# Kernel optimization log

Measured on AMD Instinct MI355X. Metric: run time of the kernel, lower is better.

The kernel has to match this reference:

```python
"""Hybrid bidirectional encoder layer: parallel MLA + bidirectional retention branches merged by
per-channel sigmoid gates, then a squared-ReLU MLP, both sub-layers with sandwich RMSNorm.

Inputs : x_prompt (BATCH, SEQ, D_MODEL), x_sample (DEC_BATCH, DEC_SEQ, D_MODEL), shared weights
         (every weight carries a leading DEPTH axis).
Outputs: (y_prompt (BATCH, SEQ, D_MODEL), y_sample (DEC_BATCH, DEC_SEQ, D_MODEL)).
"""
import jax, jax.numpy as jnp
from jax import lax
import numpy as np

D_MODEL = 1024
BATCH = 32
SEQ = 2048
DEPTH = 1
DEC_BATCH = 4
DEC_SEQ = 8192

MLA_HEADS = 8
Q_LORA = 256
KV_LORA = 128
NOPE_DIM = 64
ROPE_DIM = 32
MLA_V_DIM = 64
Q_BLOCK = 128
RET_HEADS = 8
RET_QK_DIM = 64
RET_V_DIM = 128
CHUNK = 128
D_FF = 4 * D_MODEL
ROPE_THETA = 10000.0
EPS = 1e-6

SPLITS = (Q_LORA, KV_LORA, ROPE_DIM,
          RET_HEADS * RET_QK_DIM, RET_HEADS * RET_QK_DIM,
          RET_HEADS * RET_V_DIM, RET_HEADS * RET_V_DIM,
          D_MODEL, D_MODEL)
D_IN = sum(SPLITS)


def rms_norm(x, g=None):
    xf = x.astype(jnp.float32)
    y = xf * lax.rsqrt(jnp.mean(xf * xf, axis=-1, keepdims=True) + EPS)
    if g is not None:
        y = y * g.astype(jnp.float32)
    return y.astype(x.dtype)


def rope_tables(seq, dim):
    inv = 1.0 / (ROPE_THETA ** (jnp.arange(0, dim, 2, dtype=jnp.float32) / dim))
    ang = jnp.arange(seq, dtype=jnp.float32)[:, None] * inv[None, :]
    return jnp.cos(ang), jnp.sin(ang)


def apply_rope(x, cos, sin):
    half = x.shape[-1] // 2
    x1 = x[..., :half].astype(jnp.float32)
    x2 = x[..., half:].astype(jnp.float32)
    return jnp.concatenate([x1 * cos - x2 * sin, x1 * sin + x2 * cos], axis=-1).astype(x.dtype)


def mla_attention(q_nope, q_rope, k_nope, k_rope, v):
    """Bidirectional softmax attention swept over 128-query blocks.
    q_nope/k_nope (B,S,H,Dn), q_rope (B,S,H,Dr), k_rope (B,S,Dr) shared by heads, v (B,S,H,Dv)."""
    B, S, H, _ = q_nope.shape
    nb = S // Q_BLOCK
    scale = (NOPE_DIM + ROPE_DIM) ** -0.5

    def block(args):
        qn, qr = args
        s = (jnp.einsum('bqhd,bkhd->bhqk', qn, k_nope)
             + jnp.einsum('bqhd,bkd->bhqk', qr, k_rope))
        p = jax.nn.softmax(s.astype(jnp.float32) * scale, axis=-1).astype(v.dtype)
        return jnp.einsum('bhqk,bkhd->bqhd', p, v)

    qn_b = q_nope.reshape(B, nb, Q_BLOCK, H, NOPE_DIM).transpose(1, 0, 2, 3, 4)
    qr_b = q_rope.reshape(B, nb, Q_BLOCK, H, ROPE_DIM).transpose(1, 0, 2, 3, 4)
    out = lax.map(block, (qn_b, qr_b))
    return out.transpose(1, 0, 2, 3, 4).reshape(B, S, H * MLA_V_DIM)


def retention_dir(q, k, v, log_gamma, inclusive):
    """One-direction chunkwise-recurrent retention with per-head decay gamma = exp(log_gamma).
    q,k (B,H,S,Dk), v (B,H,S,Dv). Position i attends keys j<=i (inclusive) or j<i with weight gamma^(i-j)."""
    B, H, S, Dk = q.shape
    Dv = v.shape[-1]
    n = S // CHUNK
    lg = log_gamma.astype(jnp.float32)
    idx = jnp.arange(CHUNK, dtype=jnp.float32)
    diff = idx[:, None] - idx[None, :]
    mask = (diff >= 0) if inclusive else (diff > 0)
    intra = jnp.where(mask[None], jnp.exp(lg[:, None, None] * jnp.maximum(diff, 0.0)[None]), 0.0)
    q_dec = jnp.exp(lg[:, None] * (idx[None, :] + 1.0))
    k_dec = jnp.exp(lg[:, None] * (CHUNK - 1.0 - idx[None, :]))
    chunk_dec = jnp.exp(lg * CHUNK)

    qc = q.reshape(B, H, n, CHUNK, Dk)
    kc = k.reshape(B, H, n, CHUNK, Dk)
    vc = v.reshape(B, H, n, CHUNK, Dv)

    s = jnp.einsum('bhnid,bhnjd->bhnij', qc, kc) * intra[:, None]
    o_intra = jnp.einsum('bhnij,bhnjv->bhniv', s, vc)

    kv = jnp.einsum('bhnjd,bhnjv->nbhdv', kc * k_dec[:, None, :, None], vc).astype(jnp.float32)

    def step(state, kv_n):
        return state * chunk_dec[None, :, None, None] + kv_n, state

    _, states = lax.scan(step, jnp.zeros((B, H, Dk, Dv), jnp.float32), kv)
    o_cross = jnp.einsum('bhnid,nbhdv->bhniv', qc * q_dec[:, None, :, None], states)
    return (o_intra + o_cross).reshape(B, H, S, Dv).astype(v.dtype)


def mixer(h, w_in, g_q_norm, w_q_up, g_kv_norm, w_kv_up, w_branch_a,
          ret_log_decay_fwd, ret_log_decay_bwd, w_branch_b, w_out):
    B, S, _ = h.shape
    offsets = np.cumsum(np.array(SPLITS))[:-1].tolist()
    c_q, c_kv, k_r, rq, rk, rv, rg, ga, gb = jnp.split(h @ w_in, offsets, axis=-1)

    cos_m, sin_m = rope_tables(S, ROPE_DIM)
    q = (rms_norm(c_q, g_q_norm) @ w_q_up).reshape(B, S, MLA_HEADS, NOPE_DIM + ROPE_DIM)
    q_nope, q_rope = q[..., :NOPE_DIM], q[..., NOPE_DIM:]
    q_rope = apply_rope(q_rope, cos_m[:, None, :], sin_m[:, None, :])
    kv = (rms_norm(c_kv, g_kv_norm) @ w_kv_up).reshape(B, S, MLA_HEADS, NOPE_DIM + MLA_V_DIM)
    k_nope, v_a = kv[..., :NOPE_DIM], kv[..., NOPE_DIM:]
    k_rope = apply_rope(k_r, cos_m, sin_m)
    a = mla_attention(q_nope, q_rope, k_nope, k_rope, v_a) @ w_branch_a

    cos_r, sin_r = rope_tables(S, RET_QK_DIM)
    rq = apply_rope(rq.reshape(B, S, RET_HEADS, RET_QK_DIM), cos_r[:, None, :], sin_r[:, None, :])
    rk = apply_rope(rk.reshape(B, S, RET_HEADS, RET_QK_DIM), cos_r[:, None, :], sin_r[:, None, :])
    rq = rq.transpose(0, 2, 1, 3)
    rk = (rk * (RET_QK_DIM ** -0.5)).transpose(0, 2, 1, 3)
    rv = rv.reshape(B, S, RET_HEADS, RET_V_DIM).transpose(0, 2, 1, 3)
    o_f = retention_dir(rq, rk, rv, ret_log_decay_fwd, True)
    o_b = jnp.flip(retention_dir(jnp.flip(rq, 2), jnp.flip(rk, 2), jnp.flip(rv, 2),
                                 ret_log_decay_bwd, False), 2)
    o = rms_norm((o_f + o_b).transpose(0, 2, 1, 3))
    o = o.reshape(B, S, RET_HEADS * RET_V_DIM) * jax.nn.silu(rg)
    b = o @ w_branch_b

    merged = jax.nn.sigmoid(ga) * a + jax.nn.sigmoid(gb) * b
    return merged @ w_out


def trunk(x, g_pre_mix, w_in, g_q_norm, w_q_up, g_kv_norm, w_kv_up, w_branch_a,
          ret_log_decay_fwd, ret_log_decay_bwd, w_branch_b, w_out, g_post_mix,
          g_pre_mlp, w_up, w_down, g_post_mlp):
    for l in range(DEPTH):
        h = rms_norm(x, g_pre_mix[l])
        m = mixer(h, w_in[l], g_q_norm[l], w_q_up[l], g_kv_norm[l], w_kv_up[l], w_branch_a[l],
                  ret_log_decay_fwd[l], ret_log_decay_bwd[l], w_branch_b[l], w_out[l])
        x = x + rms_norm(m, g_post_mix[l])
        h = rms_norm(x, g_pre_mlp[l])
        u = jnp.square(jax.nn.relu(h @ w_up[l]))
        x = x + rms_norm(u @ w_down[l], g_post_mlp[l])
    return x


def setup_inputs(seed: int = 0) -> dict:
    key = jax.random.key(seed)
    ks = jax.random.split(key, 24)

    def w(k, fan_in, fan_out):
        return jax.random.normal(k, (DEPTH, fan_in, fan_out), jnp.float32) * fan_in ** -0.5

    def gain(k, dim):
        return 1.0 + 0.05 * jax.random.normal(k, (DEPTH, dim), jnp.float32)

    base = jnp.log1p(-jnp.exp2(-5.0 - jnp.arange(RET_HEADS, dtype=jnp.float32)))
    dec_f = base[None] * (1.0 + 0.05 * jax.random.normal(ks[20], (DEPTH, RET_HEADS), jnp.float32))
    dec_b = base[None] * (1.0 + 0.05 * jax.random.normal(ks[21], (DEPTH, RET_HEADS), jnp.float32))
    return {
        "x_prompt": jax.random.normal(ks[0], (BATCH, SEQ, D_MODEL), jnp.float32),
        "x_sample": jax.random.normal(ks[1], (DEC_BATCH, DEC_SEQ, D_MODEL), jnp.float32),
        "g_pre_mix": gain(ks[2], D_MODEL),
        "w_in": w(ks[3], D_MODEL, D_IN),
        "g_q_norm": gain(ks[4], Q_LORA),
        "w_q_up": w(ks[5], Q_LORA, MLA_HEADS * (NOPE_DIM + ROPE_DIM)),
        "g_kv_norm": gain(ks[6], KV_LORA),
        "w_kv_up": w(ks[7], KV_LORA, MLA_HEADS * (NOPE_DIM + MLA_V_DIM)),
        "w_branch_a": w(ks[8], MLA_HEADS * MLA_V_DIM, D_MODEL),
        "ret_log_decay_fwd": dec_f,
        "ret_log_decay_bwd": dec_b,
        "w_branch_b": w(ks[9], RET_HEADS * RET_V_DIM, D_MODEL),
        "w_out": w(ks[10], D_MODEL, D_MODEL),
        "g_post_mix": gain(ks[11], D_MODEL),
        "g_pre_mlp": gain(ks[12], D_MODEL),
        "w_up": w(ks[13], D_MODEL, D_FF),
        "w_down": w(ks[14], D_FF, D_MODEL),
        "g_post_mlp": gain(ks[15], D_MODEL),
    }


def reference(x_prompt, x_sample, g_pre_mix, w_in, g_q_norm, w_q_up, g_kv_norm, w_kv_up,
              w_branch_a, ret_log_decay_fwd, ret_log_decay_bwd, w_branch_b, w_out, g_post_mix,
              g_pre_mlp, w_up, w_down, g_post_mlp):
    y_prompt = trunk(x_prompt, g_pre_mix, w_in, g_q_norm, w_q_up, g_kv_norm, w_kv_up, w_branch_a,
                     ret_log_decay_fwd, ret_log_decay_bwd, w_branch_b, w_out, g_post_mix,
                     g_pre_mlp, w_up, w_down, g_post_mlp)
    y_sample = trunk(x_sample, g_pre_mix, w_in, g_q_norm, w_q_up, g_kv_norm, w_kv_up, w_branch_a,
                     ret_log_decay_fwd, ret_log_decay_bwd, w_branch_b, w_out, g_post_mix,
                     g_pre_mlp, w_up, w_down, g_post_mlp)
    return (y_prompt, y_sample)
```

## Files before the change

kernel.hip:

```cpp
#include <hip/hip_runtime.h>
#include <hip/hip_cooperative_groups.h>
#include <cstdio>
#include <cstdint>
namespace cg = cooperative_groups;

#define LAS __attribute__((address_space(3)))
typedef unsigned short bf16_t;
typedef short bf16x8 __attribute__((ext_vector_type(8)));
typedef float f32x4 __attribute__((ext_vector_type(4)));
typedef float f32x16 __attribute__((ext_vector_type(16)));
typedef unsigned u32x4 __attribute__((ext_vector_type(4)));
typedef unsigned u32x2 __attribute__((ext_vector_type(2)));

namespace pg8 {
constexpr int BM = 256, BK = 64, HALF = 128, HTB = HALF * BK * 2, STAGE_BYTES = 8 * HTB, NXCD = 8, WGM = 8;
__host__ __device__ __forceinline__ int lds_byte(int r, int c) { const int st = (r >> 4) * 2 + (c >> 5), rr = r & 15, cc = c & 31, ob = rr * 64 + cc * 2; return st * 1024 + (ob ^ (((ob >> 9) & 1) << 5)); }
__host__ __device__ __forceinline__ void stage_rc(int b, int& R, int& C) { const int st = b / 1024, sb = b % 1024, swz = sb ^ (((sb >> 9) & 1) << 5); R = (st >> 1) * 16 + swz / 64; C = (st & 1) * 32 + (swz % 64) / 2; }
__host__ __device__ __forceinline__ int perm32(int rho) { const int n = rho >> 4, i = rho & 15; return 8 * (i >> 2) + 4 * n + (i & 3); }

struct Unit { int pm, pn; };
struct Gemm { const bf16_t* A; const bf16_t* Bt; int M, N, K; };

struct StaticOrder {
    int nM, nN, nwg, G, c;
// ... 278 lines not shown
                } else { const float pos = (float)(row & (S - 1)); float sn[4], cs[4];
#pragma unroll
                    for (int j = 0; j < 4; ++j) sincos_rev(pos, invf[j], sn[j], cs[j]);
#pragma unroll
                    for (int bj = 0; bj < 2; ++bj) { const f32x4 x1 = acc[ai][bj][m][0], x2 = acc[ai][bj][m][1]; f32x4 o1, o2;
#pragma unroll
                        for (int j = 0; j < 4; ++j) { o1[j] = (x1[j] * cs[j] - x2[j] * sn[j]) * f; o2[j] = (x1[j] * sn[j] + x2[j] * cs[j]) * f; }
                        *at<u32x4>(QR, 2u * (unsigned)(row * 256 + bj * 128 + wc * 32 + 8 * fq)) = pack8(o1, o2); } } }
    }
};

struct Epi2kv {
    static constexpr bool PERM = true;
    bf16_t *KN, *VT; const float* ssq_kv; int slog; LAS unsigned char* tscr;
    __device__ __forceinline__ void operator()(const AccT& acc, const pg8::Unit& u, int wr, int wc, int fr, int fq) const {
        asm volatile("" : "+v"(fr), "+v"(fq), "+s"(wr), "+s"(wc));
        const int pn = u.pn, S = 1 << slog; const int rowb = u.pm * 256 + wr * 64 + fr;
        if (pn < 2) {
#pragma unroll
            for (int ai = 0; ai < 2; ++ai)
#pragma unroll
                for (int m = 0; m < 4; ++m) { const int row = rowb + ai * 128 + m * 16; const float f = rsqrtf(*at<const float>(ssq_kv, 4u * (unsigned)row) * (1.0f / 128.0f) + EPS);
#pragma unroll
                    for (int bj = 0; bj < 2; ++bj) *at<u32x4>(KN, 2u * (unsigned)(row * 512 + pn * 256 + bj * 128 + wc * 32 + 8 * fq)) = pack8(acc[ai][bj][m][0] * f, acc[ai][bj][m][1] * f); }
        } else {
            LAS unsigned char* tl = tscr + (wr * 4 + wc) * (32 * TS_P); const int lane = fq * 16 + fr, rdv = lane >> 1, rh = lane & 1;
            const int p16 = 8 * ((fr >> 2) & 1) + 4 * (fr >> 3) + (fr & 3);
#pragma unroll
            for (int ai = 0; ai < 2; ++ai)
#pragma unroll
                for (int mp = 0; mp < 2; ++mp) {
                    float f[2];
#pragma unroll
                    for (int mm = 0; mm < 2; ++mm) f[mm] = rsqrtf(*at<const float>(ssq_kv, 4u * (unsigned)(rowb + ai * 128 + (2 * mp + mm) * 16)) * (1.0f / 128.0f) + EPS);
#pragma unroll
                    for (int bj = 0; bj < 2; ++bj) {
#pragma unroll
                        for (int mm = 0; mm < 2; ++mm) { const int p = 16 * mm + p16;
#pragma unroll
                            for (int n = 0; n < 2; ++n)
#pragma unroll
                                for (int j = 0; j < 4; ++j) *(LAS bf16_t*)(tl + (8 * fq + 4 * n + j) * TS_P + 2 * p) = f2bf(acc[ai][bj][2 * mp + mm][n][j] * f[mm]); }
                        const u32x4 q0 = *(const LAS u32x4*)(tl + rdv * TS_P + 32 * rh), q1 = *(const LAS u32x4*)(tl + rdv * TS_P + 32 * rh + 16);
                        const int tokb = u.pm * 256 + ai * 128 + wr * 64 + 32 * mp; const int seq = tokb >> slog, posb = tokb & (S - 1);
                        const int colb = (pn - 2) * 256 + bj * 128 + wc * 32; const int head = colb >> 6, dvh = colb & 63;
                        const unsigned gb = 2u * (unsigned)(((seq * 8 + head) * 64 + dvh + rdv) * S + posb + 16 * rh);
                        *at<u32x4>(VT, gb) = q0; *at<u32x4>(VT, gb + 16u) = q1; } }
        }
    }
};

template <int ACT> struct EpiAct {
    static constexpr bool PERM = true;
    bf16_t* O; int ldc;
    __device__ __forceinline__ void operator()(const AccT& acc, const pg8::Unit& u, int wr, int wc, int fr, int fq) const {
        asm volatile("" : "+v"(fr), "+v"(fq), "+s"(wr), "+s"(wc));
        const int rowb = u.pm * 256 + wr * 64 + fr; int colt = u.pn * 256; unsigned boff = 0u; bool silu = false;
        if (ACT == 1) { const int t = u.pn >> 2; boff = (unsigned)t * (unsigned)(TG * 1024 * 2); colt = (u.pn & 3) * 256; silu = (t == 0); }
#pragma unroll
        for (int ai = 0; ai < 2; ++ai)
#pragma unroll
            for (int m = 0; m < 4; ++m) { const int row = rowb + ai * 128 + m * 16;
#pragma unroll
                for (int bj = 0; bj < 2; ++bj) { f32x4 v[2] = {acc[ai][bj][m][0], acc[ai][bj][m][1]};
#pragma unroll
                    for (int n = 0; n < 2; ++n)
#pragma unroll
                        for (int j = 0; j < 4; ++j) { const float x = v[n][j];
                            if (ACT == 1) { const float sg = sigmoidf_(x); v[n][j] = silu ? x * sg : sg; }
                            else { const float r = fmaxf(x, 0.f); v[n][j] = r * r; } }
                    *at<u32x4>(O, boff + 2u * (unsigned)(row * ldc + colt + bj * 128 + wc * 32 + 8 * fq)) = pack8(v[0], v[1]); } }
    }
};

struct Epi4 {
    static constexpr bool PERM = true;
    const bf16_t* SGA; bf16_t* MA;
    __device__ __forceinline__ void operator()(const AccT& acc, const pg8::Unit& u, int wr, int wc, int fr, int fq) const {
        asm volatile("" : "+v"(fr), "+v"(fq), "+s"(wr), "+s"(wc));
        const int rowb = u.pm * 256 + wr * 64 + fr;
#pragma unroll
        for (int ai = 0; ai < 2; ++ai)
#pragma unroll
            for (int m = 0; m < 4; ++m) { const int row = rowb + ai * 128 + m * 16;
#pragma unroll
                for (int bj = 0; bj < 2; ++bj) { const unsigned off = (unsigned)(row * 1024 + u.pn * 256 + bj * 128 + wc * 32 + 8 * fq);
                    const u32x4 gq = *at<const u32x4>(SGA, 2u * off); const f32x4 a0 = acc[ai][bj][m][0], a1 = acc[ai][bj][m][1];
                    f32x4 o0, o1; o0[0] = a0[0] * bf_lo(gq.x); o0[1] = a0[1] * bf_hi(gq.x); o0[2] = a0[2] * bf_lo(gq.y); o0[3] = a0[3] * bf_hi(gq.y);
                    o1[0] = a1[0] * bf_lo(gq.z); o1[1] = a1[1] * bf_hi(gq.z); o1[2] = a1[2] * bf_lo(gq.w); o1[3] = a1[3] * bf_hi(gq.w);
                    *at<u32x4>(MA, 2u * off) = pack8(o0, o1); } }
    }
};
struct Epi5 {
    static constexpr bool PERM = true;
    const bf16_t* SGB; const bf16_t* MA; bf16_t* MG;
    __device__ __forceinline__ void operator()(const AccT& acc, const pg8::Unit& u, int wr, int wc, int fr, int fq) const {
        asm volatile("" : "+v"(fr), "+v"(fq), "+s"(wr), "+s"(wc));
        const int rowb = u.pm * 256 + wr * 64 + fr;
#pragma unroll
        for (int ai = 0; ai < 2; ++ai)
#pragma unroll
            for (int m = 0; m < 4; ++m) { const int row = rowb + ai * 128 + m * 16;
#pragma unroll
                for (int bj = 0; bj < 2; ++bj) { const unsigned off = (unsigned)(row * 1024 + u.pn * 256 + bj * 128 + wc * 32 + 8 * fq);
                    const u32x4 gq = *at<const u32x4>(SGB, 2u * off); const f32x4 a0 = acc[ai][bj][m][0], a1 = acc[ai][bj][m][1];
                    const u32x4 mq = *at<const u32x4>(MA, 2u * off); f32x4 o0 = (f32x4){bf_lo(mq.x), bf_hi(mq.x), bf_lo(mq.y), bf_hi(mq.y)}, o1 = (f32x4){bf_lo(mq.z), bf_hi(mq.z), bf_lo(mq.w), bf_hi(mq.w)};
                    o0[0] += a0[0] * bf_lo(gq.x); o0[1] += a0[1] * bf_hi(gq.x); o0[2] += a0[2] * bf_lo(gq.y); o0[3] += a0[3] * bf_hi(gq.y);
                    o1[0] += a1[0] * bf_lo(gq.z); o1[1] += a1[1] * bf_hi(gq.z); o1[2] += a1[2] * bf_lo(gq.w); o1[3] += a1[3] * bf_hi(gq.w);
                    *at<u32x4>(MG, 2u * off) = pack8(o0, o1); } }
    }
};
struct EpiF32Ssq {
    static constexpr bool PERM = true;
    bf16_t* O; float* ssq;
    __device__ __forceinline__ void operator()(const AccT& acc, const pg8::Unit& u, int wr, int wc, int fr, int fq) const {
        asm volatile("" : "+v"(fr), "+v"(fq), "+s"(wr), "+s"(wc));
        const int rowb = u.pm * 256 + wr * 64 + fr;
#pragma unroll
        for (int ai = 0; ai < 2; ++ai)
#pragma unroll
            for (int m = 0; m < 4; ++m) { const int row = rowb + ai * 128 + m * 16; float s = 0.f;
#pragma unroll
                for (int bj = 0; bj < 2; ++bj) { const unsigned off = (unsigned)(row * 1024 + u.pn * 256 + bj * 128 + wc * 32 + 8 * fq); const f32x4 v0 = acc[ai][bj][m][0], v1 = acc[ai][bj][m][1];
// ... 13 lines not shown

__device__ __forceinline__ int src_col(int mode, int n, int coff) {
    if (mode == 0) return coff + n;
    if (mode == 1) {
        if (n < 256) return n;
        if (n < 384) return n;
        if (n < 416) { const int c = n - 384; return 384 + 16 * ((c >> 2) & 1) + 4 * (c >> 3) + (c & 3); }
        if (n < 512) return -1;
        if (n < 1536) { const int c = (n - 512) & 511, base = (n < 1024) ? 416 : 928; const int head = c >> 6, w = c & 63; return base + 64 * head + 32 * ((w >> 2) & 1) + 4 * (w >> 3) + (w & 3); }
        return 1440 + (n - 1536);
    }
    if (mode == 2) {
        if (n < 512) return 96 * (n >> 6) + (n & 63);
        const int c = n - 512, head = c >> 5, w = c & 31; return 96 * head + 64 + 16 * ((w >> 2) & 1) + 4 * (w >> 3) + (w & 3);
    }
    if (n < 512) return 128 * (n >> 6) + (n & 63);
    { const int c = n - 512; return 128 * (c >> 6) + 64 + (c & 63); }
}
struct CW { const float* W; int ldw, K, Nout, mode, coff; const float* gk; bf16_t* out; };
__device__ __forceinline__ void convert_item(const CW& c, int it) {
    const int n = it % c.Nout, kb = (it / c.Nout) * 64; const int sc = src_col(c.mode, n, c.coff);
#pragma unroll 2
    for (int sub = 0; sub < 8; ++sub) { const int k0 = kb + 8 * sub;
        float v[8];
#pragma unroll
        for (int e = 0; e < 8; ++e) { float x = (sc >= 0) ? c.W[(size_t)(k0 + e) * c.ldw + sc] : 0.f; if (c.gk) x *= c.gk[k0 + e]; v[e] = x; }
        u32x4 w; w.x = pg8::cvt_pk_bf16(v[0], v[1]); w.y = pg8::cvt_pk_bf16(v[2], v[3]); w.z = pg8::cvt_pk_bf16(v[4], v[5]); w.w = pg8::cvt_pk_bf16(v[6], v[7]);
        *(u32x4*)(c.out + (size_t)n * c.K + k0) = w; }
}

__device__ __forceinline__ float ssq4(const f32x4& v) { return (v[0] * v[0] + v[1] * v[1]) + (v[2] * v[2] + v[3] * v[3]); }
__device__ __forceinline__ u32x2 pk4(const f32x4& y) { u32x2 w; w.x = pg8::cvt_pk_bf16(y[0], y[1]); w.y = pg8::cvt_pk_bf16(y[2], y[3]); return w; }
__device__ __forceinline__ f32x4 unpk4(const u32x2& w) { return (f32x4){bf_lo(w.x), bf_hi(w.x), bf_lo(w.y), bf_hi(w.y)}; }
constexpr int RP_NR = 2;
__device__ __forceinline__ void rowpass0(const float* x, const float* g, bf16_t* HBF, int gw, int ngw, int lane) {
    f32x4 gv[4];
#pragma unroll
    for (int j = 0; j < 4; ++j) gv[j] = ((const f32x4*)g)[64 * j + lane];
    for (int r = gw; r < TG; r += RP_NR * ngw) {
        f32x4 v[RP_NR][4]; int rr[RP_NR];
#pragma unroll
        for (int k = 0; k < RP_NR; ++k) { rr[k] = (r + k * ngw < TG) ? r + k * ngw : r; const f32x4* xr = (const f32x4*)(x + (size_t)rr[k] * DM) + lane;
#pragma unroll
            for (int j = 0; j < 4; ++j) v[k][j] = __builtin_nontemporal_load(xr + 64 * j); }
#pragma unroll
        for (int k = 0; k < RP_NR; ++k) { float s = 0.f;
#pragma unroll
            for (int j = 0; j < 4; ++j) s += ssq4(v[k][j]);
            const float rs = rsqrtf(wave_sum(s) * (1.0f / DM) + EPS); u32x2* o = (u32x2*)(HBF + (size_t)rr[k] * DM) + lane;
#pragma unroll
            for (int j = 0; j < 4; ++j) o[64 * j] = pk4(v[k][j] * rs * gv[j]); }
    }
}
__device__ __forceinline__ void rowpass1(const float* x, const bf16_t* MF, const float* ssq_m, const float* g1, const float* g2, bf16_t* X1, bf16_t* H2, int gw, int ngw, int lane) {
    f32x4 g1v[4], g2v[4];
#pragma unroll
    for (int j = 0; j < 4; ++j) { g1v[j] = ((const f32x4*)g1)[64 * j + lane]; g2v[j] = ((const f32x4*)g2)[64 * j + lane]; }
    for (int r = gw; r < TG; r += RP_NR * ngw) {
        f32x4 v[RP_NR][4]; u32x2 wv[RP_NR][4]; int rr[RP_NR]; float rm[RP_NR];
#pragma unroll
        for (int k = 0; k < RP_NR; ++k) { rr[k] = (r + k * ngw < TG) ? r + k * ngw : r; const f32x4* xr = (const f32x4*)(x + (size_t)rr[k] * DM) + lane; const u32x2* mr = (const u32x2*)(MF + (size_t)rr[k] * DM) + lane;
            rm[k] = ssq_m[rr[k]];
#pragma unroll
            for (int j = 0; j < 4; ++j) { v[k][j] = __builtin_nontemporal_load(xr + 64 * j); wv[k][j] = __builtin_nontemporal_load(mr + 64 * j); } }
#pragma unroll
        for (int k = 0; k < RP_NR; ++k) { const float rmk = rsqrtf(rm[k] * (1.0f / DM) + EPS); float s = 0.f;
#pragma unroll
            for (int j = 0; j < 4; ++j) { v[k][j] = v[k][j] + unpk4(wv[k][j]) * rmk * g1v[j]; s += ssq4(v[k][j]); }
            const float rs = rsqrtf(wave_sum(s) * (1.0f / DM) + EPS);
            u32x2* orow = (u32x2*)(X1 + (size_t)rr[k] * DM) + lane; u32x2* h = (u32x2*)(H2 + (size_t)rr[k] * DM) + lane;
#pragma unroll
            for (int j = 0; j < 4; ++j) { orow[64 * j] = pk4(v[k][j]); h[64 * j] = pk4(v[k][j] * rs * g2v[j]); } }
    }
}
__device__ __forceinline__ void rowpass2(const bf16_t* X1, const bf16_t* DF, const float* ssq_d, const float* g3, float* out, int gw, int ngw, int lane) {
    f32x4 g3v[4];
#pragma unroll
    for (int j = 0; j < 4; ++j) g3v[j] = ((const f32x4*)g3)[64 * j + lane];
    for (int r = gw; r < TG; r += RP_NR * ngw) {
        u32x2 xv[RP_NR][4]; u32x2 wv[RP_NR][4]; int rr[RP_NR]; float rd[RP_NR];
#pragma unroll
        for (int k = 0; k < RP_NR; ++k) { rr[k] = (r + k * ngw < TG) ? r + k * ngw : r; const u32x2* xr = (const u32x2*)(X1 + (size_t)rr[k] * DM) + lane; const u32x2* dr = (const u32x2*)(DF + (size_t)rr[k] * DM) + lane;
            rd[k] = ssq_d[rr[k]];
#pragma unroll
            for (int j = 0; j < 4; ++j) { xv[k][j] = __builtin_nontemporal_load(xr + 64 * j); wv[k][j] = __builtin_nontemporal_load(dr + 64 * j); } }
        asm volatile("" ::: "memory");
#pragma unroll
        for (int k = 0; k < RP_NR; ++k) { const float rdk = rsqrtf(rd[k] * (1.0f / DM) + EPS); f32x4* orow = (f32x4*)(out + (size_t)rr[k] * DM) + lane;
#pragma unroll
            for (int j = 0; j < 4; ++j) __builtin_nontemporal_store(unpk4(xv[k][j]) + unpk4(wv[k][j]) * rdk * g3v[j], orow + 64 * j); }
    }
}

#define LDS_BARRIER() asm volatile("s_waitcnt lgkmcnt(0)\n\ts_barrier" ::: "memory")
__device__ __forceinline__ void gload16_async(u32x4& r, const void* base, unsigned off) { r = *at<const u32x4>(base, off); }
#define VM_WAIT_N(n) asm volatile("s_waitcnt vmcnt(" #n ")" ::: "memory")
constexpr int AT_KP = 208, AT_VP = 144, AT_KB = 64 * AT_KP, AT_VB = 64 * AT_VP, AT_STAGE = AT_KB + AT_VB;
__device__ __forceinline__ void attn_phase(LAS unsigned char* lds, bf16_t* QN, bf16_t* OUT, const bf16_t* QR, const bf16_t* KN, const bf16_t* KR, const bf16_t* VT, int slog, int nseq, int vcu, int G) {
    int tid_ = threadIdx.x; asm volatile("" : "+v"(tid_));
    const int tid = tid_, w = __builtin_amdgcn_readfirstlane(tid >> 6), grp = w >> 2, lane = tid & 63, qi = lane & 31, hi = lane >> 5;
    const int S = 1 << slog, nqb = S >> 8, nunits = nseq * 8 * nqb, ntile = S >> 6;
    const int lk_row = tid >> 3, lk_c = tid & 7;
    const int lr_row = (tid & 255) >> 2, lr_c = tid & 3;
    const int lv_row = tid >> 3, lv_c = tid & 7;
    if (grp == 1) __builtin_amdgcn_s_setprio(1);
    for (int un = vcu; un < nunits; un += G) {
        const int qb = un % nqb, sh = un / nqb, h = sh & 7, seq = sh >> 3;
        const unsigned tokq = (unsigned)(seq * S + qb * 256 + w * 32 + qi);
        bf16x8 Qf[6];
#pragma unroll
        for (int s = 0; s < 4; ++s) Qf[s] = *at<const bf16x8>(QN, 2u * (tokq * 512u + (unsigned)(64 * h + 16 * s + 8 * hi)));
#pragma unroll
        for (int s = 0; s < 2; ++s) Qf[4 + s] = *at<const bf16x8>(QR, 2u * (tokq * 256u + (unsigned)(32 * h + 16 * s + 8 * hi)));
        f32x16 o0, o1, negm, p0, p1;
#pragma unroll
        for (int i = 0; i < 16; ++i) { o0[i] = 0.f; o1[i] = 0.f; negm[i] = 0.f; p0[i] = 0.f; p1[i] = 0.f; }
        float lsum = 0.f;
        const unsigned kn_off = 2u * (unsigned)((seq * S + lk_row) * 512 + 64 * h + 8 * lk_c);
        const unsigned kr_off = 2u * (unsigned)((seq * S + lr_row) * 32 + 8 * lr_c);
        const unsigned vt_off = 2u * (unsigned)(((seq * 8 + h) * 64 + lv_row) * S + 8 * lv_c);
        u32x4 rk = (u32x4){0u, 0u, 0u, 0u}, rr = rk, rv = rk, rk2 = rk, rr2 = rk, rv2 = rk;
        gload16_async(rk, KN, kn_off); gload16_async(rr, KR, kr_off); gload16_async(rv, VT, vt_off);
        VM_WAIT_N(0);
        LDS_BARRIER();
        *(LAS u32x4*)(lds + lk_row * AT_KP + 16 * lk_c) = rk;
// ... 40 lines not shown
            _Pragma("unroll") for (int s2 = 0; s2 < 2; ++s2) { vg[2 * s2] = *(const LAS bf16x8*)(Vs + qi * AT_VP + 64 + 32 * s2 + 16 * hi); vg[2 * s2 + 1] = *(const LAS bf16x8*)(Vs + (32 + qi) * AT_VP + 64 + 32 * s2 + 16 * hi); } \
            _Pragma("unroll") for (int s2 = 0; s2 < 2; ++s2) { o0 = __builtin_amdgcn_mfma_f32_32x32x16_bf16(vf[2 * s2], pf[0][s2], o0, 0, 0, 0); o1 = __builtin_amdgcn_mfma_f32_32x32x16_bf16(vf[2 * s2 + 1], pf[0][s2], o1, 0, 0, 0); } \
            __builtin_amdgcn_sched_barrier(0); \
            _Pragma("unroll") for (int s2 = 0; s2 < 2; ++s2) { o0 = __builtin_amdgcn_mfma_f32_32x32x16_bf16(vg[2 * s2], pf[1][s2], o0, 0, 0, 0); o1 = __builtin_amdgcn_mfma_f32_32x32x16_bf16(vg[2 * s2 + 1], pf[1][s2], o1, 0, 0, 0); } \
        } while (0)
#define AT_FEEDK(TN, RK, RR) do { const int tn_ = (TN); const unsigned tl_ = (unsigned)((tn_ + 2 < ntile) ? tn_ + 2 : ntile - 1); LAS unsigned char* Kn_ = lds + (tn_ & 1) * AT_STAGE; \
            *(LAS u32x4*)(Kn_ + lk_row * AT_KP + 16 * lk_c) = RK; \
            if (tid < 256) *(LAS u32x4*)(Kn_ + lr_row * AT_KP + 128 + 16 * lr_c) = RR; \
            gload16_async(RK, KN, kn_off + tl_ * 65536u); gload16_async(RR, KR, kr_off + tl_ * 4096u); \
            LDS_BARRIER(); } while (0)
#define AT_FEEDV(TN, RV) do { const int tn_ = (TN); const unsigned tl_ = (unsigned)((tn_ + 2 < ntile) ? tn_ + 2 : ntile - 1); LAS unsigned char* Kn_ = lds + (tn_ & 1) * AT_STAGE; \
            *(LAS u32x4*)(Kn_ + AT_KB + lv_row * AT_VP + 16 * lv_c) = RV; \
            gload16_async(RV, VT, vt_off + tl_ * 128u); \
            LDS_BARRIER(); } while (0)
        if (grp == 0) {
            for (int t = 0; t < ntile; t += 2) {
                AT_H1(t); AT_FEEDK(t + 1, rk, rr); AT_H2(t); AT_FEEDV(t + 1, rv);
                AT_H1(t + 1); AT_FEEDK(t + 2, rk2, rr2); AT_H2(t + 1); AT_FEEDV(t + 2, rv2);
            }
            AT_FEEDK(ntile + 1, rk, rr);
        } else {
            AT_FEEDK(1, rk, rr);
            for (int t = 0; t < ntile; t += 2) {
                AT_H1(t); AT_FEEDV(t + 1, rv); AT_H2(t); AT_FEEDK(t + 2, rk2, rr2);
                AT_H1(t + 1); AT_FEEDV(t + 2, rv2); AT_H2(t + 1); AT_FEEDK(t + 3, rk, rr);
            }
        }
#undef AT_FEEDK
#undef AT_FEEDV
#undef AT_H1
#undef AT_H2
        VM_WAIT_N(0);
        lsum += __shfl_xor(lsum, 32);
        const float inv = 1.0f / lsum;
        const unsigned op = 2u * (tokq * 512u + (unsigned)(64 * h + 4 * hi));
#pragma unroll
        for (int g4 = 0; g4 < 4; ++g4) {
            u32x2 a, b;
            a.x = pg8::cvt_pk_bf16(o0[4 * g4 + 0] * inv, o0[4 * g4 + 1] * inv); a.y = pg8::cvt_pk_bf16(o0[4 * g4 + 2] * inv, o0[4 * g4 + 3] * inv);
            b.x = pg8::cvt_pk_bf16(o1[4 * g4 + 0] * inv, o1[4 * g4 + 1] * inv); b.y = pg8::cvt_pk_bf16(o1[4 * g4 + 2] * inv, o1[4 * g4 + 3] * inv);
            *at<u32x2>(OUT, op + 16u * g4) = a; *at<u32x2>(OUT, op + 64u + 16u * g4) = b;
        }
    }
    __builtin_amdgcn_s_setprio(0);
    __syncthreads();
}

constexpr int RA_P = 288;
__device__ __forceinline__ void retA_phase(LAS unsigned char* lds, const bf16_t* RK, const bf16_t* RVT, bf16_t* ST, const float* ldf, const float* ldb, int slog, int nseq, int vcu, int G) {
    int tid_ = threadIdx.x; asm volatile("" : "+v"(tid_));
    const int tid = tid_, w = tid >> 6, lane = tid & 63, r16 = lane & 15, q = lane >> 4;
    const int S = 1 << slog, nch = S >> 7, nunits = nseq * 8 * nch;
    const int var = w >> 2, dvb = (w & 3) * 32;
    const int kq = (w >> 2) * 32 + (lane & 31), key0 = 2 * kq, dseg = ((w & 3) * 2 + (lane >> 5)) * 8;
#define RA_LOAD(UN) do { const int un_ = (UN); const int ch_ = un_ % nch, sh_ = un_ / nch, h_ = sh_ & 7, seq_ = sh_ >> 3; const size_t tokc_ = (size_t)seq_ * S + ch_ * 128; \
        pa = *(const u32x4*)(RK + (tokc_ + key0) * 512 + 64 * h_ + dseg); pb = *(const u32x4*)(RK + (tokc_ + key0 + 1) * 512 + 64 * h_ + dseg); \
        _Pragma("unroll") for (int b2 = 0; b2 < 2; ++b2) _Pragma("unroll") for (int ks = 0; ks < 4; ++ks) \
            pvf[b2][ks] = *(const bf16x8*)(RVT + ((size_t)(seq_ * 8 + h_) * 128 + dvb + 16 * b2 + r16) * S + ch_ * 128 + 32 * ks + 8 * q); } while (0)
    u32x4 pa, pb; bf16x8 pvf[2][4];
    if (vcu < nunits) RA_LOAD(vcu);
    for (int un = vcu; un < nunits; un += G) {
        const int ch = un % nch, sh = un / nch, h = sh & 7, seq = sh >> 3;
        const size_t tokc = (size_t)seq * S + ch * 128;
        const float lgf = ldf[h] * LOG2E, lgb = ldb[h] * LOG2E;
        bf16x8 vf[2][4];
        {
            const u32x4 a = pa, b = pb;
#pragma unroll
            for (int b2 = 0; b2 < 2; ++b2)
#pragma unroll
                for (int ks = 0; ks < 4; ++ks) vf[b2][ks] = pvf[b2][ks];
            const float sf0 = fast_exp2(lgf * (float)(127 - key0)), sf1 = fast_exp2(lgf * (float)(126 - key0)), sb0 = fast_exp2(lgb * (float)key0), sb1 = fast_exp2(lgb * (float)(key0 + 1));
            const int kp = (key0 & ~31) | (8 * ((key0 >> 2) & 3) + 4 * ((key0 >> 4) & 1) + (key0 & 3));
            const unsigned wa[4] = {a.x, a.y, a.z, a.w}, wb[4] = {b.x, b.y, b.z, b.w};
#pragma unroll
            for (int e = 0; e < 4; ++e) { const float a0 = bf_lo(wa[e]), a1 = bf_hi(wa[e]), b0 = bf_lo(wb[e]), b1 = bf_hi(wb[e]);
                LAS unsigned char* r0 = lds + (dseg + 2 * e) * RA_P + 2 * kp;
                *(LAS unsigned*)(r0) = pg8::cvt_pk_bf16(a0 * sf0, b0 * sf1); *(LAS unsigned*)(r0 + RA_P) = pg8::cvt_pk_bf16(a1 * sf0, b1 * sf1);
                *(LAS unsigned*)(r0 + 64 * RA_P) = pg8::cvt_pk_bf16(a0 * sb0, b0 * sb1); *(LAS unsigned*)(r0 + 65 * RA_P) = pg8::cvt_pk_bf16(a1 * sb0, b1 * sb1); }
        }
        __syncthreads();
        if (un + G < nunits) RA_LOAD(un + G);
        f32x4 acc[4][2];
#pragma unroll
        for (int db = 0; db < 4; ++db)
#pragma unroll
            for (int b2 = 0; b2 < 2; ++b2) acc[db][b2] = (f32x4){0.f, 0.f, 0.f, 0.f};
        const LAS unsigned char* Kx = lds + var * 64 * RA_P;
#pragma unroll
        for (int db = 0; db < 4; ++db)
#pragma unroll
            for (int ks = 0; ks < 4; ++ks) { const bf16x8 kf = *(const LAS bf16x8*)(Kx + (16 * db + r16) * RA_P + 64 * ks + 16 * q);
#pragma unroll
                for (int b2 = 0; b2 < 2; ++b2) acc[db][b2] = __builtin_amdgcn_mfma_f32_16x16x32_bf16(kf, vf[b2][ks], acc[db][b2], 0, 0, 0); }
        bf16_t* stp = ST + ((size_t)((tokc >> 7) * 8 + h) * 2 + var) * 8192;
#pragma unroll
        for (int db = 0; db < 4; ++db)
#pragma unroll
            for (int b2 = 0; b2 < 2; ++b2) { u32x2 wv2; wv2.x = pg8::cvt_pk_bf16(acc[db][b2][0], acc[db][b2][1]); wv2.y = pg8::cvt_pk_bf16(acc[db][b2][2], acc[db][b2][3]);
                *(u32x2*)(stp + (dvb + 16 * b2 + r16) * 64 + 16 * db + 4 * q) = wv2; }
        __syncthreads();
    }
#undef RA_LOAD
}
__device__ __forceinline__ void retB_phase(bf16_t* ST, const float* ldf, const float* ldb, int slog, int nseq, long gtid, long gthreads) {
    const int S = 1 << slog, nch = S >> 7; const long items = (long)nseq * 8 * 2 * 1024;
    for (long it = gtid; it < items; it += gthreads) {
        const int vec = (int)(it & 1023), var = (int)((it >> 10) & 1), h = (int)((it >> 11) & 7), seq = (int)(it >> 14);
        const float gam = fast_exp2((var ? ldb[h] : ldf[h]) * LOG2E * 128.0f);
        float run[8];
#pragma unroll
        for (int e = 0; e < 8; ++e) run[e] = 0.f;
        for (int n0 = 0; n0 < nch; n0 += 16) {
            u32x4 v[16]; bf16_t* p[16];
#pragma unroll
            for (int j = 0; j < 16; ++j) { const int n = var ? (nch - 1 - (n0 + j)) : (n0 + j); p[j] = ST + ((size_t)((seq * nch + n) * 8 + h) * 2 + var) * 8192 + vec * 8; v[j] = *(const u32x4*)p[j]; }
#pragma unroll
            for (int j = 0; j < 16; ++j) {
                u32x4 o; o.x = pg8::cvt_pk_bf16(run[0], run[1]); o.y = pg8::cvt_pk_bf16(run[2], run[3]); o.z = pg8::cvt_pk_bf16(run[4], run[5]); o.w = pg8::cvt_pk_bf16(run[6], run[7]);
                *(u32x4*)p[j] = o;
                run[0] = run[0] * gam + bf_lo(v[j].x); run[1] = run[1] * gam + bf_hi(v[j].x); run[2] = run[2] * gam + bf_lo(v[j].y); run[3] = run[3] * gam + bf_hi(v[j].y);
                run[4] = run[4] * gam + bf_lo(v[j].z); run[5] = run[5] * gam + bf_hi(v[j].z); run[6] = run[6] * gam + bf_lo(v[j].w); run[7] = run[7] * gam + bf_hi(v[j].w);
            }
        }
    }
}
constexpr int RC_KP = 160, RC_VP = 288, RC_SP = 160;
constexpr int RC_K = 0, RC_V = 128 * RC_KP, RC_SF = RC_V + 128 * RC_VP, RC_SB = RC_SF + 128 * RC_SP;
__device__ __forceinline__ void retC_phase(LAS unsigned char* lds, const bf16_t* RQ, const bf16_t* RK, const bf16_t* RVT, const bf16_t* ST, const bf16_t* SRG, bf16_t* OB,
                                           const float* ldf, const float* ldb, int slog, int nseq, int vcu, int G) {
    int tid_ = threadIdx.x; asm volatile("" : "+v"(tid_));
    const int tid = tid_, w = tid >> 6, lane = tid & 63, r16 = lane & 15, q = lane >> 4;
// ... 157 lines not shown
#define ST ((bf16_t*)WSP(A_ST))
#define G3 ((bf16_t*)WSP(A_G3))
#define SRG G3
#define SGA (G3 + (size_t)TG * 1024)
#define SGB (G3 + (size_t)2 * TG * 1024)
#define OB ((bf16_t*)WSP(A_OB))
#define MA ((bf16_t*)WSP(A_MA))
#define MG ((bf16_t*)WSP(A_MG))
#define MF ((bf16_t*)WSP(A_MF))
#define H2 ((bf16_t*)WSP(A_H2))
#define U ((bf16_t*)WSP(A_U))
#define DF ((bf16_t*)WSP(A_DF))
#define X1 ((bf16_t*)WSP(A_X1))
#define SSQP(g, k) (SSQ + (size_t)((g) * 4 + (k)) * TG)
#ifndef PHSEL
#define PHSEL -1
#endif
#define SEL(n) if constexpr (PHSEL < 0 || PHSEL == (n))
#define PHASE_BEGIN ArgsP ap = ap0; asm volatile("" : "+s"(ap)); unsigned char* ws = ap->ws; int tidp = threadIdx.x; asm volatile("" : "+v"(tidp)); \
    const int lane = tidp & 63, wave = tidp >> 6; const int vcu = (G % 8 == 0) ? (bx % 8) * (G / 8) + bx / 8 : bx; const long gtid = (long)bx * 512 + tidp, gthreads = (long)G * 512; const int gw = bx * 8 + wave, ngw = G * 8; \
    const float* xg = (g < 2) ? ap->x_prompt + (size_t)g * TG * DM : ap->x_sample; float* outg = ap->out + (size_t)g * TG * DM; \
    (void)lane; (void)vcu; (void)gtid; (void)gthreads; (void)gw; (void)ngw; (void)xg; (void)outg; (void)ws;

__global__ void __launch_bounds__(512, 2) fwd_megakernel(Args a_unused) {
    extern __shared__ __attribute__((aligned(16))) unsigned char lds_raw[];
    LAS unsigned char* lds = (LAS unsigned char*)lds_raw;
    cg::grid_group grid = cg::this_grid();
    typedef const __attribute__((address_space(4))) Args* ArgsP;
    ArgsP ap0 = (ArgsP)__builtin_amdgcn_kernarg_segment_ptr();
    const int G = gridDim.x, bx = blockIdx.x;
    volatile LAS unsigned* bst = (volatile LAS unsigned*)(lds + 131072 + 64);
    if (threadIdx.x < 2) bst[threadIdx.x] = 0u;
    __syncthreads();
    XcdBarrier xbar = xcd_barrier_post((unsigned*)(ap0->ws + WS_BAR), bst);
#define GSYNC() xcd_barrier(xbar)
    for (int g = 0; g < NGROUPS; ++g) {
        const int slog = (g < 2) ? 11 : 13, nseq = (g < 2) ? 16 : 4;

        if (g == 0) {
        { PHASE_BEGIN
            for (long i = gtid; i < (long)NGROUPS * 4 * TG; i += gthreads) SSQ[i] = 0.f;
            {
                constexpr int I0 = N1A * 16, I1 = N1B * 16, I2 = NQ * 4, I3 = NKV * 2, I4 = 1024 * 8, I5 = 1024 * 16, I6 = 1024 * 16, I7 = 4096 * 16, I8 = 1024 * 64;
                constexpr int ITOT = I0 + I1 + I2 + I3 + I4 + I5 + I6 + I7 + I8;
                for (int it = (int)gtid; it < ITOT; it += (int)gthreads) {
                    int r = it; CW c;
                    if (r < I0) c = CW{ap->w_in, 5536, 1024, N1A, 1, 0, nullptr, W1A};
                    else if ((r -= I0) < I1) c = CW{ap->w_in, 5536, 1024, N1B, 0, 2464, nullptr, W1B};
                    else if ((r -= I1) < I2) c = CW{ap->w_q_up, 768, 256, NQ, 2, 0, ap->g_q_norm, WQ};
                    else if ((r -= I2) < I3) c = CW{ap->w_kv_up, 1024, 128, NKV, 3, 0, ap->g_kv_norm, WKV};
                    else if ((r -= I3) < I4) c = CW{ap->w_branch_a, 1024, 512, 1024, 0, 0, nullptr, WA};
                    else if ((r -= I4) < I5) c = CW{ap->w_branch_b, 1024, 1024, 1024, 0, 0, nullptr, WB};
                    else if ((r -= I5) < I6) c = CW{ap->w_out, 1024, 1024, 1024, 0, 0, nullptr, WO};
                    else if ((r -= I6) < I7) c = CW{ap->w_up, 4096, 1024, 4096, 0, 0, nullptr, WU};
                    else { r -= I7; c = CW{ap->w_down, 1024, 4096, 1024, 0, 0, nullptr, WD}; }
                    convert_item(c, r);
                }
            }
            rowpass0(xg, ap->g_pre_mix, HBF, gw, ngw, lane);
        }
        if (G == 0x7fffffff) grid.sync(); else GSYNC();
        }
        { PHASE_BEGIN
        SEL(1) { pg8::Gemm gm{HBF, W1A, TG, N1A, 1024}; pg8::StaticOrder S; S.init(TG, N1A, G, bx);
          Epi1 E{CQ, CKV, KR, RQ, RK, RVT, SSQP(g, 0), SSQP(g, 1), slog, lds + LDS_TSCR};
          pg8::gemm_phase<Epi1, pg8::StaticOrder, true, true>(lds, gm, S, E); }
        }
        GSYNC();
        { PHASE_BEGIN
        SEL(20) { pg8::Gemm gm{CQ, WQ, TG, NQ, 256}; pg8::StaticOrder S; S.init(TG, NQ, G, bx);
          Epi2q E{QN, QR, SSQP(g, 0), slog};
          pg8::gemm_phase<Epi2q, pg8::StaticOrder, true, true>(lds, gm, S, E); }
        SEL(21) { pg8::Gemm gm{CKV, WKV, TG, NKV, 128}; pg8::StaticOrder S; S.init(TG, NKV, G, bx);
          Epi2kv E{KN, VT, SSQP(g, 1), slog, lds + LDS_TSCR};
          pg8::gemm_phase<Epi2kv, pg8::StaticOrder, true, true>(lds, gm, S, E); }
        SEL(22) retA_phase(lds, RK, RVT, ST, ap->ldf, ap->ldb, slog, nseq, vcu, G);
#ifdef PROBE_RET2
        retA_phase(lds, RK, RVT, ST, ap->ldf, ap->ldb, slog, nseq, vcu, G);
#endif
        }
        GSYNC();
        { PHASE_BEGIN
        SEL(30) retB_phase(ST, ap->ldf, ap->ldb, slog, nseq, gtid, gthreads);
#ifdef PROBE_ATTN2
        attn_phase(lds, QN, OB, QR, KN, KR, VT, slog, nseq, vcu, G);
#endif
        SEL(31) attn_phase(lds, QN, QN, QR, KN, KR, VT, slog, nseq, vcu, G);
        SEL(32) { pg8::Gemm gm{HBF, W1B, TG, N1B, 1024}; pg8::StaticOrder S; S.init(TG, N1B, G, bx);
          EpiAct<1> E{G3, 1024};
          pg8::gemm_phase<EpiAct<1>, pg8::StaticOrder, true, true>(lds, gm, S, E); }
        }
        GSYNC();
        { PHASE_BEGIN
        SEL(40) retC_phase(lds, RQ, RK, RVT, ST, SRG, OB, ap->ldf, ap->ldb, slog, nseq, vcu, G);
#ifdef PROBE_RET2
        retC_phase(lds, RQ, RK, RVT, ST, SRG, OB, ap->ldf, ap->ldb, slog, nseq, vcu, G);
#endif
        SEL(41) { pg8::Gemm gm{QN, WA, TG, 1024, 512}; pg8::StaticOrder S; S.init(TG, 1024, G, bx);
          Epi4 E{SGA, MA};
          pg8::gemm_phase<Epi4, pg8::StaticOrder, true, true>(lds, gm, S, E); }
        }
        GSYNC();
        { PHASE_BEGIN
        SEL(5) { pg8::Gemm gm{OB, WB, TG, 1024, 1024}; pg8::StaticOrder S; S.init(TG, 1024, G, bx);
          Epi5 E{SGB, MA, MG};
          pg8::gemm_phase<Epi5, pg8::StaticOrder, true, true>(lds, gm, S, E); }
        }
        GSYNC();
        { PHASE_BEGIN
        SEL(6) { pg8::Gemm gm{MG, WO, TG, 1024, 1024}; pg8::StaticOrder S; S.init(TG, 1024, G, bx);
          EpiF32Ssq E{MF, SSQP(g, 2)};
          pg8::gemm_phase<EpiF32Ssq, pg8::StaticOrder, true, true>(lds, gm, S, E); }
        }
        GSYNC();
        { PHASE_BEGIN
        SEL(7) rowpass1(xg, MF, SSQP(g, 2), ap->g_post_mix, ap->g_pre_mlp, X1, H2, gw, ngw, lane);
        }
        GSYNC();
        { PHASE_BEGIN
        SEL(8) { pg8::Gemm gm{H2, WU, TG, DFF, 1024}; pg8::StaticOrder S; S.init(TG, DFF, G, bx);
          EpiAct<2> E{U, DFF};
          pg8::gemm_phase<EpiAct<2>, pg8::StaticOrder, true, true>(lds, gm, S, E);
#ifdef PROBE_UP2
          pg8::gemm_phase<EpiAct<2>, pg8::StaticOrder, true, true>(lds, gm, S, E);
#endif
        }
        }
        GSYNC();
        { PHASE_BEGIN
        SEL(9) { pg8::Gemm gm{U, WD, TG, 1024, DFF}; pg8::StaticOrder S; S.init(TG, 1024, G, bx);
          EpiF32Ssq E{DF, SSQP(g, 3)};
          pg8::gemm_phase<EpiF32Ssq, pg8::StaticOrder, true, true>(lds, gm, S, E); }
        }
        GSYNC();
        { PHASE_BEGIN
        SEL(10) rowpass2(X1, DF, SSQP(g, 3), ap->g_post_mlp, outg, gw, ngw, lane);
        if (g + 1 < NGROUPS) { const float* xn = (g + 1 < 2) ? ap->x_prompt + (size_t)(g + 1) * TG * DM : ap->x_sample; rowpass0(xn, ap->g_pre_mix, HBF, gw, ngw, lane); }
        }
        if (g + 1 < NGROUPS) GSYNC();
#ifdef PROBE_SYNC
        for (int i_ = 0; i_ < 10; ++i_) GSYNC();
#endif
    }
}

extern "C" void kernel_launch(void* const* d_in, const int* in_sizes, int n_in, void* d_out, int out_size, void* d_ws, size_t ws_size, hipStream_t stream) {
    static int grid = 0;
    if (grid == 0) {
        if (n_in != 18 || ws_size < WS_NEED) { fprintf(stderr, "kernel_launch: unexpected n_in %d / ws %zu (need %zu)\n", n_in, ws_size, (size_t)WS_NEED); grid = -1; return; }
        int dev = 0, cus = 0, per_cu = 0;
        (void)hipGetDevice(&dev); (void)hipDeviceGetAttribute(&cus, hipDeviceAttributeMultiprocessorCount, dev);
        if (hipFuncSetAttribute((const void*)fwd_megakernel, hipFuncAttributeMaxDynamicSharedMemorySize, LDS_BYTES) != hipSuccess) { fprintf(stderr, "hipFuncSetAttribute failed\n"); grid = -1; return; }
        if (hipOccupancyMaxActiveBlocksPerMultiprocessor(&per_cu, (const void*)fwd_megakernel, 512, LDS_BYTES) != hipSuccess || per_cu < 1) { fprintf(stderr, "occupancy query: %d\n", per_cu); per_cu = 1; }
        (void)hipGetLastError();
        grid = cus;
    }
    if (grid < 0) return;
    Args a{};
    a.x_prompt = (const float*)d_in[0]; a.x_sample = (const float*)d_in[1]; a.g_pre_mix = (const float*)d_in[2]; a.w_in = (const float*)d_in[3];
    a.g_q_norm = (const float*)d_in[4]; a.w_q_up = (const float*)d_in[5]; a.g_kv_norm = (const float*)d_in[6]; a.w_kv_up = (const float*)d_in[7];
    a.w_branch_a = (const float*)d_in[8]; a.ldf = (const float*)d_in[9]; a.ldb = (const float*)d_in[10]; a.w_branch_b = (const float*)d_in[11];
    a.w_out = (const float*)d_in[12]; a.g_post_mix = (const float*)d_in[13]; a.g_pre_mlp = (const float*)d_in[14]; a.w_up = (const float*)d_in[15];
    a.w_down = (const float*)d_in[16]; a.g_post_mlp = (const float*)d_in[17];
    a.out = (float*)d_out; a.ws = (unsigned char*)d_ws;
    if (hipMemsetAsync((char*)d_ws + WS_BAR, 0, 16384, stream) != hipSuccess) { fprintf(stderr, "memset failed\n"); return; }
    void* args[] = {&a};
    hipError_t e = hipLaunchCooperativeKernel((const void*)fwd_megakernel, dim3(grid), dim3(512), args, LDS_BYTES, stream);
    if (e != hipSuccess) fprintf(stderr, "cooperative launch failed: %s (grid %d)\n", hipGetErrorString(e), grid);
}
```

Baseline: 5.620 ms.

## Fold pre-MLP RMSNorm into up-proj weights and epilogue; rework retention key staging

The pre-MLP RMSNorm gain is folded into the converted w_up weights. The per-row rsqrt scale is applied in the squared-ReLU epilogue as rs² (relu(x*rs)^2 = rs²·relu(x)^2), so rowpass1 no longer writes the normalized H2 buffer and the up GEMM reads X1 directly. This removes one full activation write/read pass. Separately, the retention phase-A key load is remapped so each thread handles one key with 16 dims instead of two keys, storing scalar bf16 into LDS. That adds more LDS store instructions and changes rounding slightly, since the norm is applied after bf16 X1 rather than before.

```diff
diff --git a/kernel.hip b/kernel.hip
--- a/kernel.hip
+++ b/kernel.hip
@@ -354,7 +354,7 @@
 
 template <int ACT> struct EpiAct {
     static constexpr bool PERM = true;
-    bf16_t* O; int ldc;
+    bf16_t* O; int ldc; const float* rs2;
     __device__ __forceinline__ void operator()(const AccT& acc, const pg8::Unit& u, int wr, int wc, int fr, int fq) const {
         asm volatile("" : "+v"(fr), "+v"(fq), "+s"(wr), "+s"(wc));
         const int rowb = u.pm * 256 + wr * 64 + fr; int colt = u.pn * 256; unsigned boff = 0u; bool silu = false;
@@ -362,7 +362,7 @@
 #pragma unroll
         for (int ai = 0; ai < 2; ++ai)
 #pragma unroll
-            for (int m = 0; m < 4; ++m) { const int row = rowb + ai * 128 + m * 16;
+            for (int m = 0; m < 4; ++m) { const int row = rowb + ai * 128 + m * 16; float rsq = 1.0f; if (ACT == 2) rsq = *at<const float>(rs2, 4u * (unsigned)row);
 #pragma unroll
                 for (int bj = 0; bj < 2; ++bj) { f32x4 v[2] = {acc[ai][bj][m][0], acc[ai][bj][m][1]};
 #pragma unroll
@@ -370,7 +370,7 @@
 #pragma unroll
                         for (int j = 0; j < 4; ++j) { const float x = v[n][j];
                             if (ACT == 1) { const float sg = sigmoidf_(x); v[n][j] = silu ? x * sg : sg; }
-                            else { const float r = fmaxf(x, 0.f); v[n][j] = r * r; } }
+                            else { const float r = fmaxf(x, 0.f); v[n][j] = r * r * rsq; } }
                     *at<u32x4>(O, boff + 2u * (unsigned)(row * ldc + colt + bj * 128 + wc * 32 + 8 * fq)) = pack8(v[0], v[1]); } }
     }
 };
@@ -490,10 +490,10 @@
             for (int j = 0; j < 4; ++j) o[64 * j] = pk4(v[k][j] * rs * gv[j]); }
     }
 }
-__device__ __forceinline__ void rowpass1(const float* x, const bf16_t* MF, const float* ssq_m, const float* g1, const float* g2, bf16_t* X1, bf16_t* H2, int gw, int ngw, int lane) {
-    f32x4 g1v[4], g2v[4];
-#pragma unroll
-    for (int j = 0; j < 4; ++j) { g1v[j] = ((const f32x4*)g1)[64 * j + lane]; g2v[j] = ((const f32x4*)g2)[64 * j + lane]; }
+__device__ __forceinline__ void rowpass1(const float* x, const bf16_t* MF, const float* ssq_m, const float* g1, bf16_t* X1, float* rs2, int gw, int ngw, int lane) {
+    f32x4 g1v[4];
+#pragma unroll
+    for (int j = 0; j < 4; ++j) g1v[j] = ((const f32x4*)g1)[64 * j + lane];
     for (int r = gw; r < TG; r += RP_NR * ngw) {
         f32x4 v[RP_NR][4]; u32x2 wv[RP_NR][4]; int rr[RP_NR]; float rm[RP_NR];
 #pragma unroll
@@ -506,9 +506,9 @@
 #pragma unroll
             for (int j = 0; j < 4; ++j) { v[k][j] = v[k][j] + unpk4(wv[k][j]) * rmk * g1v[j]; s += ssq4(v[k][j]); }
             const float rs = rsqrtf(wave_sum(s) * (1.0f / DM) + EPS);
-            u32x2* orow = (u32x2*)(X1 + (size_t)rr[k] * DM) + lane; u32x2* h = (u32x2*)(H2 + (size_t)rr[k] * DM) + lane;
-#pragma unroll
-            for (int j = 0; j < 4; ++j) { orow[64 * j] = pk4(v[k][j]); h[64 * j] = pk4(v[k][j] * rs * g2v[j]); } }
+            u32x2* orow = (u32x2*)(X1 + (size_t)rr[k] * DM) + lane; if (lane == 0) rs2[rr[k]] = rs * rs;
+#pragma unroll
+            for (int j = 0; j < 4; ++j) orow[64 * j] = pk4(v[k][j]); }
     }
 }
 __device__ __forceinline__ void rowpass2(const bf16_t* X1, const bf16_t* DF, const float* ssq_d, const float* g3, float* out, int gw, int ngw, int lane) {
@@ -655,9 +655,9 @@
     const int tid = tid_, w = tid >> 6, lane = tid & 63, r16 = lane & 15, q = lane >> 4;
     const int S = 1 << slog, nch = S >> 7, nunits = nseq * 8 * nch;
     const int var = w >> 2, dvb = (w & 3) * 32;
-    const int kq = (w >> 2) * 32 + (lane & 31), key0 = 2 * kq, dseg = ((w & 3) * 2 + (lane >> 5)) * 8;
+    const int key = tid >> 2, d0 = (tid & 3) * 16;
 #define RA_LOAD(UN) do { const int un_ = (UN); const int ch_ = un_ % nch, sh_ = un_ / nch, h_ = sh_ & 7, seq_ = sh_ >> 3; const size_t tokc_ = (size_t)seq_ * S + ch_ * 128; \
-        pa = *(const u32x4*)(RK + (tokc_ + key0) * 512 + 64 * h_ + dseg); pb = *(const u32x4*)(RK + (tokc_ + key0 + 1) * 512 + 64 * h_ + dseg); \
+        pa = *(const u32x4*)(RK + (tokc_ + key) * 512 + 64 * h_ + d0); pb = *(const u32x4*)(RK + (tokc_ + key) * 512 + 64 * h_ + d0 + 8); \
         _Pragma("unroll") for (int b2 = 0; b2 < 2; ++b2) _Pragma("unroll") for (int ks = 0; ks < 4; ++ks) \
             pvf[b2][ks] = *(const bf16x8*)(RVT + ((size_t)(seq_ * 8 + h_) * 128 + dvb + 16 * b2 + r16) * S + ch_ * 128 + 32 * ks + 8 * q); } while (0)
     u32x4 pa, pb; bf16x8 pvf[2][4];
@@ -673,14 +673,13 @@
             for (int b2 = 0; b2 < 2; ++b2)
 #pragma unroll
                 for (int ks = 0; ks < 4; ++ks) vf[b2][ks] = pvf[b2][ks];
-            const float sf0 = fast_exp2(lgf * (float)(127 - key0)), sf1 = fast_exp2(lgf * (float)(126 - key0)), sb0 = fast_exp2(lgb * (float)key0), sb1 = fast_exp2(lgb * (float)(key0 + 1));
-            const int kp = (key0 & ~31) | (8 * ((key0 >> 2) & 3) + 4 * ((key0 >> 4) & 1) + (key0 & 3));
-            const unsigned wa[4] = {a.x, a.y, a.z, a.w}, wb[4] = {b.x, b.y, b.z, b.w};
-#pragma unroll
-            for (int e = 0; e < 4; ++e) { const float a0 = bf_lo(wa[e]), a1 = bf_hi(wa[e]), b0 = bf_lo(wb[e]), b1 = bf_hi(wb[e]);
-                LAS unsigned char* r0 = lds + (dseg + 2 * e) * RA_P + 2 * kp;
-                *(LAS unsigned*)(r0) = pg8::cvt_pk_bf16(a0 * sf0, b0 * sf1); *(LAS unsigned*)(r0 + RA_P) = pg8::cvt_pk_bf16(a1 * sf0, b1 * sf1);
-                *(LAS unsigned*)(r0 + 64 * RA_P) = pg8::cvt_pk_bf16(a0 * sb0, b0 * sb1); *(LAS unsigned*)(r0 + 65 * RA_P) = pg8::cvt_pk_bf16(a1 * sb0, b1 * sb1); }
+            const float sf = fast_exp2(lgf * (float)(127 - key)), sb = fast_exp2(lgb * (float)key);
+            const int kp = (key & ~31) | (8 * ((key >> 2) & 3) + 4 * ((key >> 4) & 1) + (key & 3));
+            const unsigned wv[8] = {a.x, a.y, a.z, a.w, b.x, b.y, b.z, b.w};
+#pragma unroll
+            for (int e = 0; e < 8; ++e) { const float x0 = bf_lo(wv[e]), x1 = bf_hi(wv[e]);
+                *(LAS bf16_t*)(lds + (d0 + 2 * e) * RA_P + 2 * kp) = f2bf(x0 * sf); *(LAS bf16_t*)(lds + (d0 + 2 * e + 1) * RA_P + 2 * kp) = f2bf(x1 * sf);
+                *(LAS bf16_t*)(lds + 64 * RA_P + (d0 + 2 * e) * RA_P + 2 * kp) = f2bf(x0 * sb); *(LAS bf16_t*)(lds + 64 * RA_P + (d0 + 2 * e + 1) * RA_P + 2 * kp) = f2bf(x1 * sb); }
         }
         __syncthreads();
         if (un + G < nunits) RA_LOAD(un + G);
@@ -944,7 +943,7 @@
                     else if ((r -= I3) < I4) c = CW{ap->w_branch_a, 1024, 512, 1024, 0, 0, nullptr, WA};
                     else if ((r -= I4) < I5) c = CW{ap->w_branch_b, 1024, 1024, 1024, 0, 0, nullptr, WB};
                     else if ((r -= I5) < I6) c = CW{ap->w_out, 1024, 1024, 1024, 0, 0, nullptr, WO};
-                    else if ((r -= I6) < I7) c = CW{ap->w_up, 4096, 1024, 4096, 0, 0, nullptr, WU};
+                    else if ((r -= I6) < I7) c = CW{ap->w_up, 4096, 1024, 4096, 0, 0, ap->g_pre_mlp, WU};
                     else { r -= I7; c = CW{ap->w_down, 1024, 4096, 1024, 0, 0, nullptr, WD}; }
                     convert_item(c, r);
                 }
@@ -979,7 +978,7 @@
 #endif
         SEL(31) attn_phase(lds, QN, QN, QR, KN, KR, VT, slog, nseq, vcu, G);
         SEL(32) { pg8::Gemm gm{HBF, W1B, TG, N1B, 1024}; pg8::StaticOrder S; S.init(TG, N1B, G, bx);
-          EpiAct<1> E{G3, 1024};
+          EpiAct<1> E{G3, 1024, nullptr};
           pg8::gemm_phase<EpiAct<1>, pg8::StaticOrder, true, true>(lds, gm, S, E); }
         }
         GSYNC();
@@ -1006,12 +1005,12 @@
         }
         GSYNC();
         { PHASE_BEGIN
-        SEL(7) rowpass1(xg, MF, SSQP(g, 2), ap->g_post_mix, ap->g_pre_mlp, X1, H2, gw, ngw, lane);
+        SEL(7) rowpass1(xg, MF, SSQP(g, 2), ap->g_post_mix, X1, SSQP(g, 0), gw, ngw, lane);
         }
         GSYNC();
         { PHASE_BEGIN
-        SEL(8) { pg8::Gemm gm{H2, WU, TG, DFF, 1024}; pg8::StaticOrder S; S.init(TG, DFF, G, bx);
-          EpiAct<2> E{U, DFF};
+        SEL(8) { pg8::Gemm gm{X1, WU, TG, DFF, 1024}; pg8::StaticOrder S; S.init(TG, DFF, G, bx);
+          EpiAct<2> E{U, DFF, SSQP(g, 0)};
           pg8::gemm_phase<EpiAct<2>, pg8::StaticOrder, true, true>(lds, gm, S, E);
 #ifdef PROBE_UP2
           pg8::gemm_phase<EpiAct<2>, pg8::StaticOrder, true, true>(lds, gm, S, E);
```

After: 5.576 ms. About the same (-0.8%).
